# Optimization experiments

Hardware: AMD Instinct MI355X
Metric: run time of the kernel (lower is better)

The kernel has to match this reference:

```python
"""Interleaved hybrid decoder trunk: RWKV-7 time mixing and DeepSeek-style sparse attention
(lightning indexer + top-k gathered MLA/MQA attention with a shared T5 relative bias), each
followed by a causal depthwise-conv gated FFN, with DeepNorm post-LayerNorm residuals.

Input  x: (BATCH, SEQ, D_MODEL) float32.
Output   : (BATCH, SEQ, D_MODEL).
Layer i uses mixer (i mod 2): even layers RWKV-7, odd layers DSA. All mixing is causal.
"""
import math
import jax, jax.numpy as jnp
from jax import lax

D_MODEL = 1024
BATCH = 32
SEQ = 2048
DEPTH = 4

N_MIXERS = 2
RWKV_HEAD = 64
RWKV_HEADS = D_MODEL // RWKV_HEAD
DECAY_LORA = 64
AAA_LORA = 64
MV_LORA = 32
GATE_LORA = 160
GN_EPS = 64e-5
N_RWKV_BRANCHES = 6
ATT_HEADS = 16
QK_HEAD = 64
V_HEAD = 64
Q_LORA = 256
KV_LORA = 128
IDX_HEADS = 8
IDX_DIM = 64
TOPK_MAX = 256
Q_BLOCK = 128
DSA_IN = Q_LORA + KV_LORA + IDX_DIM + IDX_HEADS
REL_BUCKETS = 32
REL_MAX_DIST = 128
D_FF = 2816
CONV_W = 3
DN_ALPHA = (2 * DEPTH) ** 0.25
DN_BETA = (8 * DEPTH) ** -0.25
LN_EPS = 1e-5


def layer_norm(x, g, b, eps=LN_EPS):
    xf = x.astype(jnp.float32)
    mu = xf.mean(-1, keepdims=True)
    var = jnp.square(xf - mu).mean(-1, keepdims=True)
    return ((xf - mu) * lax.rsqrt(var + eps) * g + b).astype(x.dtype)


def rms_norm(x, g, eps=1e-6):
    xf = x.astype(jnp.float32)
    return (xf * lax.rsqrt(jnp.square(xf).mean(-1, keepdims=True) + eps) * g).astype(x.dtype)


def token_shift(x):
    return jnp.pad(x, ((0, 0), (1, 0), (0, 0)))[:, :-1]


def t5_bucket(dist):
    n = jnp.maximum(dist, 0)
    max_exact = REL_BUCKETS // 2
    nf = jnp.maximum(n, 1).astype(jnp.float32)
    large = max_exact + (jnp.log(nf / max_exact) / math.log(REL_MAX_DIST / max_exact)
                         * (REL_BUCKETS - max_exact)).astype(jnp.int32)
    large = jnp.minimum(large, REL_BUCKETS - 1)
    return jnp.where(n < max_exact, n, large)


def _wkv7_step(state, inp):
    r_t, w_t, k_t, v_t, a_t, b_t = inp
    sa = jnp.einsum('bhvk,bhk->bhv', state, a_t)
    state = (state * w_t[:, :, None, :] + sa[..., None] * b_t[:, :, None, :]
             + v_t[..., None] * k_t[:, :, None, :])
    y = jnp.einsum('bhvk,bhk->bhv', state, r_t)
    return state, y


def rwkv7_time_mix(x, v_first, vres, mix, w_rkv, w0, w1, w2, a0, a1, a2, g1, g2,
                   k_k, k_a, r_k, lnx_g, lnx_b, w_o):
    B, S, D = x.shape
    H, N = RWKV_HEADS, RWKV_HEAD
    f32 = jnp.float32
    xx = token_shift(x) - x
    xm = x[None] + xx[None] * mix[:, None, None, :]
    r, k, v = jnp.einsum('nbsd,nde->nbse', xm[:3], w_rkv)
    xv, xw, xa, xg = xm[2], xm[3], xm[4], xm[5]
    w_log = -jax.nn.softplus(-(w0 + jnp.tanh(xw @ w1) @ w2)) - 0.5
    decay = jnp.exp(-jnp.exp(w_log.astype(f32)))
    if vres is None:
        v_first = v
    else:
        v0, v1, v2 = vres
        v = v + (v_first - v) * jax.nn.sigmoid(v0 + (xv @ v1) @ v2)
    a = jax.nn.sigmoid(a0 + (xa @ a1) @ a2)
    g = jax.nn.sigmoid(xg @ g1) @ g2
    heads = lambda t: t.reshape(B, S, H, N)
    kk = heads(k * k_k).astype(f32)
    kk = kk / jnp.maximum(jnp.sqrt(jnp.sum(kk * kk, -1, keepdims=True)), 1e-12)
    k = k * (1 + (a - 1) * k_a)
    rh, kh, vh, ah = heads(r), heads(k), heads(v), heads(a)
    tm = lambda t: jnp.moveaxis(t.astype(f32), 1, 0)
    xs = (tm(rh), tm(heads(decay)), tm(kh), tm(vh), tm(-kk), tm(kk * ah.astype(f32)))
    state0 = jnp.zeros((B, H, N, N), f32)
    _, y = lax.scan(_wkv7_step, state0, xs)
    y = jnp.moveaxis(y, 0, 1)
    mu = y.mean(-1, keepdims=True)
    var = jnp.square(y - mu).mean(-1, keepdims=True)
    y = ((y - mu) * lax.rsqrt(var + GN_EPS)).reshape(B, S, D) * lnx_g + lnx_b
    bonus = jnp.sum(rh * kh * r_k, -1, keepdims=True) * vh
    y = (y.astype(x.dtype) + bonus.reshape(B, S, D)) * g
    return y @ w_o, v_first


def dsa_attention(x, w_in, q_norm_g, kv_norm_g, w_uq, w_uk, w_uv, w_qidx, kidx_g, kidx_b,
                  rel_bias, w_o):
    B, S, D = x.shape
    H = ATT_HEADS
    topk = min(TOPK_MAX, S // 4)
    h = x @ w_in
    c_q, c_kv, k_idx, w_idx = jnp.split(
        h, [Q_LORA, Q_LORA + KV_LORA, Q_LORA + KV_LORA + IDX_DIM], axis=-1)
    c_q = rms_norm(c_q, q_norm_g)
    c_kv = rms_norm(c_kv, kv_norm_g)
    q = (c_q @ w_uq).reshape(B, S, H, QK_HEAD)
    q_idx = (c_q @ w_qidx).reshape(B, S, IDX_HEADS, IDX_DIM)
    k_idx = layer_norm(k_idx, kidx_g, kidx_b)
    w_idx = w_idx * (IDX_HEADS ** -0.5 * IDX_DIM ** -0.5)
    nb = S // Q_BLOCK
    blk = lambda t: jnp.swapaxes(t.reshape((B, nb, Q_BLOCK) + t.shape[2:]), 0, 1)
    starts = jnp.arange(nb, dtype=jnp.int32) * Q_BLOCK
    key_pos = jnp.arange(S, dtype=jnp.int32)
    qk_scale = QK_HEAD ** -0.5

    def block(args):
        q_b, qi_b, wi_b, t0 = args
        t_pos = t0 + jnp.arange(Q_BLOCK, dtype=jnp.int32)
        s_idx = jnp.einsum('bthd,bsd->bths', qi_b, k_idx)
        score = jnp.einsum('bths,bth->bts', jax.nn.relu(s_idx), wi_b).astype(jnp.float32)
        causal = key_pos[None, :] <= t_pos[:, None]
        score = jnp.where(causal[None], score, -jnp.inf)
        _, sel = lax.top_k(score, topk)
        kv_sel = jax.vmap(lambda c, i: c[i])(c_kv, sel)
        q_abs = jnp.einsum('bthd,hdc->bthc', q_b, w_uk)
        logits = jnp.einsum('bthc,btkc->bhtk', q_abs, kv_sel).astype(jnp.float32) * qk_scale
        dist = t_pos[None, :, None] - sel
        bias = rel_bias[t5_bucket(dist)].astype(jnp.float32)
        logits = logits + jnp.moveaxis(bias, -1, 1)
        logits = jnp.where((dist >= 0)[:, None], logits, -jnp.inf)
        p = jax.nn.softmax(logits, axis=-1).astype(x.dtype)
        o_lat = jnp.einsum('bhtk,btkc->bthc', p, kv_sel)
        o = jnp.einsum('bthc,hcv->bthv', o_lat, w_uv)
        return o.reshape(B, Q_BLOCK, H * V_HEAD)

    o = lax.map(block, (blk(q), blk(q_idx), blk(w_idx), starts))
    o = jnp.swapaxes(o, 0, 1).reshape(B, S, H * V_HEAD)
    return o @ w_o


def conv_ffn(x, w_up, conv_w, conv_b, w_down):
    S = x.shape[1]
    u = x @ w_up
    up = jnp.pad(u, ((0, 0), (CONV_W - 1, 0), (0, 0)))
    u = sum(up[:, j:j + S] * conv_w[j] for j in range(CONV_W)) + conv_b
    gate, val = jnp.split(u, 2, axis=-1)
    return (jax.nn.silu(gate) * val) @ w_down


def setup_inputs(seed: int = 0) -> dict:
    key = jax.random.key(seed)
    ks = iter(jax.random.split(key, 64))
    f32 = jnp.float32
    n = lambda shape, scale: scale * jax.random.normal(next(ks), shape, f32)
    D, H, N = D_MODEL, RWKV_HEADS, RWKV_HEAD
    n_rwkv = (DEPTH + 1) // 2
    n_dsa = DEPTH // 2
    n_vres = max(n_rwkv - 1, 0)
    return {
        "x": n((BATCH, SEQ, D), 1.0),
        "ln_g": 1.0 + n((DEPTH, 2, D), 0.02),
        "ln_b": n((DEPTH, 2, D), 0.02),
        "rwkv_mix": jax.random.uniform(next(ks), (n_rwkv, N_RWKV_BRANCHES, D), f32),
        "rwkv_w_rkv": n((n_rwkv, 3, D, D), D ** -0.5),
        "rwkv_w0": -1.5 + n((n_rwkv, D), 1.0),
        "rwkv_w1": n((n_rwkv, D, DECAY_LORA), D ** -0.5),
        "rwkv_w2": n((n_rwkv, DECAY_LORA, D), 0.5 * DECAY_LORA ** -0.5),
        "rwkv_a0": n((n_rwkv, D), 0.1),
        "rwkv_a1": n((n_rwkv, D, AAA_LORA), D ** -0.5),
        "rwkv_a2": n((n_rwkv, AAA_LORA, D), 0.5 * AAA_LORA ** -0.5),
        "rwkv_v0": n((n_vres, D), 0.1),
        "rwkv_v1": n((n_vres, D, MV_LORA), D ** -0.5),
        "rwkv_v2": n((n_vres, MV_LORA, D), 0.5 * MV_LORA ** -0.5),
        "rwkv_g1": n((n_rwkv, D, GATE_LORA), D ** -0.5),
        "rwkv_g2": n((n_rwkv, GATE_LORA, D), GATE_LORA ** -0.5),
        "rwkv_k_k": 0.85 + n((n_rwkv, D), 0.05),
        "rwkv_k_a": 1.0 + n((n_rwkv, D), 0.05),
        "rwkv_r_k": n((n_rwkv, H, N), 0.1),
        "rwkv_lnx_g": 1.0 + n((n_rwkv, D), 0.02),
        "rwkv_lnx_b": n((n_rwkv, D), 0.02),
        "rwkv_w_o": n((n_rwkv, D, D), DN_BETA * D ** -0.5),
        "dsa_w_in": n((n_dsa, D, DSA_IN), D ** -0.5),
        "dsa_q_norm_g": 1.0 + n((n_dsa, Q_LORA), 0.02),
        "dsa_kv_norm_g": 1.0 + n((n_dsa, KV_LORA), 0.02),
        "dsa_w_uq": n((n_dsa, Q_LORA, ATT_HEADS * QK_HEAD), Q_LORA ** -0.5),
        "dsa_w_uk": n((n_dsa, ATT_HEADS, QK_HEAD, KV_LORA), KV_LORA ** -0.5),
        "dsa_w_uv": n((n_dsa, ATT_HEADS, KV_LORA, V_HEAD), KV_LORA ** -0.5),
        "dsa_w_qidx": n((n_dsa, Q_LORA, IDX_HEADS * IDX_DIM), Q_LORA ** -0.5),
        "dsa_kidx_g": 1.0 + n((n_dsa, IDX_DIM), 0.02),
        "dsa_kidx_b": n((n_dsa, IDX_DIM), 0.02),
        "dsa_w_o": n((n_dsa, ATT_HEADS * V_HEAD, D), DN_BETA * (ATT_HEADS * V_HEAD) ** -0.5),
        "rel_bias": n((REL_BUCKETS, ATT_HEADS), 0.5),
        "ffn_w_up": n((DEPTH, D, 2 * D_FF), D ** -0.5),
        "ffn_conv_w": n((DEPTH, CONV_W, 2 * D_FF), CONV_W ** -0.5),
        "ffn_conv_b": n((DEPTH, 2 * D_FF), 0.02),
        "ffn_w_down": n((DEPTH, D_FF, D), DN_BETA * D_FF ** -0.5),
    }


def reference(x, ln_g, ln_b, rwkv_mix, rwkv_w_rkv, rwkv_w0, rwkv_w1, rwkv_w2, rwkv_a0, rwkv_a1,
              rwkv_a2, rwkv_v0, rwkv_v1, rwkv_v2, rwkv_g1, rwkv_g2, rwkv_k_k, rwkv_k_a, rwkv_r_k,
              rwkv_lnx_g, rwkv_lnx_b, rwkv_w_o, dsa_w_in, dsa_q_norm_g, dsa_kv_norm_g, dsa_w_uq,
              dsa_w_uk, dsa_w_uv, dsa_w_qidx, dsa_kidx_g, dsa_kidx_b, dsa_w_o, rel_bias,
              ffn_w_up, ffn_conv_w, ffn_conv_b, ffn_w_down):
    v_first = None
    for i in range(DEPTH):
        j = i // N_MIXERS
        if i % N_MIXERS == 0:
            vres = None if j == 0 else (rwkv_v0[j - 1], rwkv_v1[j - 1], rwkv_v2[j - 1])
            h, v_first = rwkv7_time_mix(
                x, v_first, vres, rwkv_mix[j], rwkv_w_rkv[j], rwkv_w0[j], rwkv_w1[j], rwkv_w2[j],
                rwkv_a0[j], rwkv_a1[j], rwkv_a2[j], rwkv_g1[j], rwkv_g2[j], rwkv_k_k[j],
                rwkv_k_a[j], rwkv_r_k[j], rwkv_lnx_g[j], rwkv_lnx_b[j], rwkv_w_o[j])
        else:
            h = dsa_attention(
                x, dsa_w_in[j], dsa_q_norm_g[j], dsa_kv_norm_g[j], dsa_w_uq[j], dsa_w_uk[j],
                dsa_w_uv[j], dsa_w_qidx[j], dsa_kidx_g[j], dsa_kidx_b[j], rel_bias, dsa_w_o[j])
        x = layer_norm(DN_ALPHA * x + h, ln_g[i, 0], ln_b[i, 0])
        f = conv_ffn(x, ffn_w_up[i], ffn_conv_w[i], ffn_conv_b[i], ffn_w_down[i])
        x = layer_norm(DN_ALPHA * x + f, ln_g[i, 1], ln_b[i, 1])
    return x
```

## Files before the change

kernel.hip:

```cpp
#include <hip/hip_runtime.h>
#include <hip/hip_cooperative_groups.h>
#include <cstdio>
namespace cg = cooperative_groups;

constexpr int EXTRA_SYNC = 0;
#ifndef SINGLE_LAUNCH
#define SINGLE_LAUNCH 1
#endif

#define LAS __attribute__((address_space(3)))
typedef _Float16 h16;
typedef _Float16 h16x8 __attribute__((ext_vector_type(8)));
typedef _Float16 h16x4 __attribute__((ext_vector_type(4)));
typedef _Float16 h16x2 __attribute__((ext_vector_type(2)));
typedef float f32x4 __attribute__((ext_vector_type(4)));
typedef float f32x2 __attribute__((ext_vector_type(2)));
typedef unsigned u32x4 __attribute__((ext_vector_type(4)));
typedef unsigned u32x2 __attribute__((ext_vector_type(2)));

constexpr int DM = 1024, SEQ = 2048, NBATCH = 32, MTOK = NBATCH * SEQ;
constexpr int DFF = 2816;
constexpr size_t MiB = (size_t)1 << 20;
constexpr float DN_ALPHA = 1.6817928305074290f;
constexpr int LDS_BYTES = 147456;

constexpr size_t OFF_W = 0;
constexpr size_t OFF_X16 = 118 * MiB;
constexpr size_t OFF_VF = 247 * MiB;
constexpr size_t OFF_R = 375 * MiB;
constexpr size_t WS_NEED = 952 * MiB;
constexpr size_t R_R16 = OFF_R, R_K16 = OFF_R + 128 * MiB, R_V16 = OFF_R + 256 * MiB, R_G16 = OFF_R + 384 * MiB, R_HACT = OFF_R + 512 * MiB;
constexpr size_t F_U16 = OFF_R, F_ACT = OFF_R + 352 * MiB;
constexpr size_t D_HIN = OFF_R, D_O16 = OFF_R, D_QABS = OFF_R + 128 * MiB, D_QIDX = OFF_R + 384 * MiB, D_CQ = OFF_R + 448 * MiB,
                 D_CKV = OFF_R + 480 * MiB, D_CKVT = OFF_R + 496 * MiB, D_KIDX = OFF_R + 512 * MiB, D_WIDX = OFF_R + 520 * MiB, D_MASK = OFF_R + 522 * MiB;

struct Params {
    const float* in[37];
    unsigned char* ws;
    float* out;
    int ph_lo, ph_hi;
    unsigned char prog[64];
};

enum { K_PREP = 0, K_R1, K_R2, K_R3, K_R4, K_LN, K_F1, K_F2, K_F3, K_D1, K_D2, K_D3, K_D4, K_D5, K_D6, K_R0 };
enum { E_RPROJ = 0, E_LORA2, E_RESID, E_ST16, E_ST32, E_QPROJ };

__device__ __forceinline__ size_t xrow(int row) { return (size_t)(row >> 11) * 2049 + 1 + (row & 2047); }
__device__ __forceinline__ unsigned pk2(float a, float b) { h16x2 h = {(h16)a, (h16)b}; return __builtin_bit_cast(unsigned, h); }
__device__ __forceinline__ u32x4 pack8(f32x4 a, f32x4 b) { u32x4 w; w.x = pk2(a[0], a[1]); w.y = pk2(a[2], a[3]); w.z = pk2(b[0], b[1]); w.w = pk2(b[2], b[3]); return w; }
__device__ __forceinline__ void unpack8(u32x4 w, float* f) {
    h16x8 h = __builtin_bit_cast(h16x8, w);
#pragma unroll
    for (int i = 0; i < 8; ++i) f[i] = (float)h[i];
}
__device__ __forceinline__ float sigmoidf_(float x) { return 1.0f / (1.0f + __expf(-x)); }
__device__ __forceinline__ float wave_sum(float v) {
#pragma unroll
    for (int o = 32; o > 0; o >>= 1) v += __shfl_xor(v, o);
    return v;
}
#define WSYNC() asm volatile("s_waitcnt vmcnt(0) lgkmcnt(0)" ::: "memory")
__device__ __forceinline__ int opaque_tid() { int t = threadIdx.x; asm volatile("" : "+v"(t)); return t; }

namespace pg8 {
constexpr int BM = 256, BK = 64, HALF = 128, HTB = HALF * BK * 2, STAGE_BYTES = 8 * HTB, NXCD = 8, WGM = 8;
__device__ __forceinline__ int lds_byte(int r, int c) { const int st = (r >> 4) * 2 + (c >> 5), rr = r & 15, cc = c & 31, ob = rr * 64 + cc * 2; return st * 1024 + (ob ^ (((ob >> 9) & 1) << 5)); }
__device__ __forceinline__ void stage_rc(int b, int& R, int& C) { const int st = b / 1024, sb = b % 1024, swz = sb ^ (((sb >> 9) & 1) << 5); R = (st >> 1) * 16 + swz / 64; C = (st & 1) * 32 + (swz % 64) / 2; }
__device__ __forceinline__ int perm32(int rho) { const int n = rho >> 4, i = rho & 15; return 8 * (i >> 2) + 4 * n + (i & 3); }
struct Unit { int pm, pn; };
struct Gemm { const h16* A; const h16* A2; const h16* Bt; int M, N, K, lda, amode, pm0; };
struct StaticOrder {
    int nM, nN, nwg, G, c;
    __device__ void init(int M, int N, int G_, int c_) { nM = M / BM; nN = N / BM; nwg = nM * nN; G = G_; c = c_; }
    __device__ bool next(int i, Unit& u) const {
        const long L = (long)i * G + c; if (L >= nwg) return false;
        int wgid = (int)L; { const int q = nwg / NXCD, r = nwg % NXCD, xcd = wgid % NXCD, off = wgid / NXCD; wgid = (xcd < r ? xcd * (q + 1) : r * (q + 1) + (xcd - r) * q) + off; }
        const int nig = WGM * nN, gid = wgid / nig, fm = gid * WGM, gsz = (nM - fm) < WGM ? (nM - fm) : WGM;
        u.pm = fm + ((wgid % nig) % gsz); u.pn = (wgid % nig) / gsz; return true;
    }
};

struct Epi {
    int mode, pm0, j, pnoff;
    unsigned char* ws; float* out; const float* bias0; const float* bias1; const float* bias2;
    __device__ __forceinline__ void operator()(const f32x4 (&acc)[2][2][4][2], const Unit& u, int wr, int wc, int fr, int fq) const {
        const int rowl0 = u.pm * BM + wr * 64 + fr;
        const int colt = u.pn * BM + wc * 32 + 8 * fq;
        if (mode == E_RESID) {
            u32x4 xr[2][4][2];
#pragma unroll
            for (int ai = 0; ai < 2; ++ai)
#pragma unroll
                for (int m = 0; m < 4; ++m) {
                    const int rowg = rowl0 + ai * HALF + m * 16 + pm0 * BM;
                    const h16* xp = (const h16*)(ws + OFF_X16) + xrow(rowg) * 1024 + colt;
#pragma unroll
                    for (int bj = 0; bj < 2; ++bj) xr[ai][m][bj] = *(const u32x4*)(xp + bj * HALF);
                }
#pragma unroll
            for (int ai = 0; ai < 2; ++ai)
#pragma unroll
                for (int m = 0; m < 4; ++m) {
                    const int rowg = rowl0 + ai * HALF + m * 16 + pm0 * BM;
                    float* dp0 = out + (size_t)rowg * 1024 + colt;
#pragma unroll
                    for (int bj = 0; bj < 2; ++bj) {
                        float xf[8]; unpack8(xr[ai][m][bj], xf);
                        const f32x4 v0 = acc[ai][bj][m][0], v1 = acc[ai][bj][m][1];
                        f32x4 r0, r1;
#pragma unroll
                        for (int jj = 0; jj < 4; ++jj) { r0[jj] = DN_ALPHA * xf[jj] + v0[jj]; r1[jj] = DN_ALPHA * xf[4 + jj] + v1[jj]; }
                        float* dp = dp0 + bj * HALF;
                        *(f32x4*)dp = r0; *(f32x4*)(dp + 4) = r1;
                    }
                }
            return;
        }
        if (mode == E_LORA2 && (u.pn >> 2) == 3) {
            const int c0 = colt & 1023;
#pragma unroll
            for (int ai = 0; ai < 2; ++ai) {
                u32x4 lv[4][2], lf[4][2];
#pragma unroll
                for (int m = 0; m < 4; ++m) {
                    const size_t off = (size_t)(rowl0 + ai * HALF + m * 16 + pm0 * BM) * 1024 + c0;
#pragma unroll
                    for (int bj = 0; bj < 2; ++bj) { lv[m][bj] = *(const u32x4*)((const h16*)(ws + R_V16) + off + bj * HALF); lf[m][bj] = *(const u32x4*)((const h16*)(ws + OFF_VF) + off + bj * HALF); }
                }
#pragma unroll
                for (int m = 0; m < 4; ++m) {
                    const size_t off = (size_t)(rowl0 + ai * HALF + m * 16 + pm0 * BM) * 1024 + c0;
#pragma unroll
                    for (int bj = 0; bj < 2; ++bj) {
                        const int c = c0 + bj * HALF;
                        const f32x4 ba = *(const f32x4*)(bias2 + c), bb = *(const f32x4*)(bias2 + c + 4);
                        float vv[8], vf8[8]; unpack8(lv[m][bj], vv); unpack8(lf[m][bj], vf8);
                        f32x4 v0 = acc[ai][bj][m][0], v1 = acc[ai][bj][m][1];
#pragma unroll
                        for (int jj = 0; jj < 4; ++jj) {
                            v0[jj] = vv[jj] + (vf8[jj] - vv[jj]) * sigmoidf_(v0[jj] + ba[jj]);
                            v1[jj] = vv[4 + jj] + (vf8[4 + jj] - vv[4 + jj]) * sigmoidf_(v1[jj] + bb[jj]);
                        }
                        *(u32x4*)((h16*)(ws + R_V16) + off + bj * HALF) = pack8(v0, v1);
                    }
                }
            }
            return;
        }
#pragma unroll
        for (int ai = 0; ai < 2; ++ai)
#pragma unroll
            for (int m = 0; m < 4; ++m) {
                const int rowl = rowl0 + ai * HALF + m * 16;
                const int rowg = rowl + pm0 * BM;
#pragma unroll
                for (int bj = 0; bj < 2; ++bj) {
                    const int col = colt + bj * HALF;
                    f32x4 v0 = acc[ai][bj][m][0], v1 = acc[ai][bj][m][1];
                    if (mode == E_RPROJ) {
                        if (pnoff == 0) {
                            h16* dst = (h16*)(ws + (u.pn < 4 ? R_R16 : (u.pn < 8 ? R_K16 : (j == 0 ? OFF_VF : R_V16))));
                            *(u32x4*)(dst + (size_t)rowg * 1024 + (col & 1023)) = pack8(v0, v1);
                        } else if (col < 384) {
                            const int hc = col;
                            if (hc < 64) {
#pragma unroll
                                for (int jj = 0; jj < 4; ++jj) { v0[jj] = tanhf(v0[jj]); v1[jj] = tanhf(v1[jj]); }
                            } else if (hc >= 160) {
#pragma unroll
                                for (int jj = 0; jj < 4; ++jj) { v0[jj] = sigmoidf_(v0[jj]); v1[jj] = sigmoidf_(v1[jj]); }
                            }
                            *(u32x4*)((h16*)(ws + R_HACT) + (size_t)rowg * 384 + hc) = pack8(v0, v1);
                        }
                    } else if (mode == E_LORA2) {
                        const int grp = u.pn >> 2, c = col & 1023;
                        const size_t off = (size_t)rowg * 1024 + c;
                        if (grp == 0) {
                            const f32x4 ba = *(const f32x4*)(bias0 + c), bb = *(const f32x4*)(bias0 + c + 4);
#pragma unroll
                            for (int jj = 0; jj < 4; ++jj) { v0[jj] = sigmoidf_(v0[jj] + ba[jj]) * 0.6065306597f; v1[jj] = sigmoidf_(v1[jj] + bb[jj]) * 0.6065306597f; }
                            *(u32x4*)((h16*)out + off) = pack8(v0, v1);
                        } else if (grp == 1) {
                            const f32x4 ba = *(const f32x4*)(bias1 + c), bb = *(const f32x4*)(bias1 + c + 4);
#pragma unroll
                            for (int jj = 0; jj < 4; ++jj) { v0[jj] = sigmoidf_(v0[jj] + ba[jj]); v1[jj] = sigmoidf_(v1[jj] + bb[jj]); }
                            *(u32x4*)((h16*)out + (size_t)MTOK * 1024 + off) = pack8(v0, v1);
                        } else {
                            *(u32x4*)((h16*)(ws + R_G16) + off) = pack8(v0, v1);
                        }
                    } else if (mode == E_ST16) {
                        *(u32x4*)((h16*)(ws + F_U16) + (size_t)rowl * 5632 + col) = pack8(v0, v1);
                    } else if (mode == E_ST32) {
                        float* dp = (float*)(ws + D_HIN) + (size_t)rowg * 512 + col;
                        *(f32x4*)dp = v0; *(f32x4*)(dp + 4) = v1;
                    } else {
                        if (u.pn < 8) *(u32x4*)((h16*)(ws + D_QABS) + (size_t)rowg * 2048 + col) = pack8(v0, v1);
// ... 163 lines not shown
__device__ __forceinline__ h16* w_ffn_dn(unsigned char* ws, int i) { return w_ffn_up(ws, i) + (size_t)11 * MiB / 2; }
__device__ __forceinline__ h16* w_dsa_in(unsigned char* ws, int j) { return (h16*)(ws + OFF_W) + 54 * MiB + (size_t)j * (5 * MiB / 2); }
__device__ __forceinline__ h16* w_dsa_q(unsigned char* ws, int j) { return w_dsa_in(ws, j) + MiB / 2; }
__device__ __forceinline__ h16* w_dsa_uvt(unsigned char* ws, int j) { return w_dsa_in(ws, j) + 5 * MiB / 4; }
__device__ __forceinline__ h16* w_dsa_o(unsigned char* ws, int j) { return w_dsa_in(ws, j) + 3 * MiB / 2; }

__device__ __forceinline__ void prep_phase(const Params& p, unsigned char* smem) {
    const int tid = opaque_tid();
    const size_t gtid = (size_t)blockIdx.x * 512 + tid, nth = (size_t)gridDim.x * 512;
    h16* x16 = (h16*)(p.ws + OFF_X16);
    for (size_t idx = gtid; idx < (size_t)MTOK * 128; idx += nth) {
        const int row = (int)(idx >> 7), c8 = (int)(idx & 127) * 8;
        const float* sp = p.in[0] + (size_t)row * 1024 + c8;
        const f32x4 a = *(const f32x4*)sp, b = *(const f32x4*)(sp + 4);
        *(u32x4*)(x16 + xrow(row) * 1024 + c8) = pack8(a, b);
    }
    for (size_t idx = gtid; idx < (size_t)NBATCH * 128; idx += nth) {
        const int b = (int)(idx >> 7), c8 = (int)(idx & 127) * 8;
        unsigned z = 0u; asm volatile("" : "+v"(z));
        *(u32x4*)(x16 + (size_t)b * 2049 * 1024 + c8) = (u32x4){z, z, z, z};
    }
    for (size_t idx = gtid; idx < (size_t)2 * 2048 * 256; idx += nth) {
        const int j = (int)(idx >> 19), rem = (int)(idx & 524287), n = rem >> 8, q = rem & 255, h = n >> 7, c = n & 127;
        const float* uq = p.in[25] + (size_t)j * 256 * 1024 + (size_t)q * 1024 + h * 64;
        const float* uk = p.in[26] + (size_t)j * 16 * 64 * 128 + (size_t)h * 64 * 128 + c;
        float s = 0.f;
        for (int d = 0; d < 64; ++d) s += uq[d] * uk[d * 128];
        w_dsa_q(p.ws, j)[(size_t)n * 256 + q] = (h16)(s * 0.18033688011112042f);
    }
    for (size_t idx = gtid; idx < (size_t)2 * 16 * 64 * 128; idx += nth) {
        const int j = (int)(idx >> 17), rem = (int)(idx & 131071), h = rem >> 13, n = (rem >> 7) & 63, k = rem & 127;
        w_dsa_uvt(p.ws, j)[(size_t)(h * 64 + n) * 128 + k] = (h16)p.in[27][(size_t)((j * 16 + h) * 128 + k) * 64 + n];
    }
    float* tile = (float*)smem;
    for (int id = 0; id < 42; ++id) {
        const TJob J = get_job(p, id);
        const int tk = J.ldd >> 6, tn = (J.N + 63) >> 6, ntile = tk * tn;
        for (int tix = blockIdx.x; tix < ntile; tix += gridDim.x) {
            const int k0 = (tix % tk) * 64, n0 = (tix / tk) * 64;
#pragma unroll
            for (int i = 0; i < 8; ++i) {
                const int k = i * 8 + (tid >> 6), n = tid & 63, kk = k0 + k, nn = n0 + n;
                float v = 0.f;
                if (nn < J.N && J.mode != 2) {
                    if (J.mode == 1) { const int ks = kk & 1023; const float mx = J.mix[ks]; v = J.src[(size_t)ks * J.ld + nn] * (kk < 1024 ? 1.0f - mx : mx); }
                    else if (kk >= J.koff && kk < J.koff + J.K) v = J.src[(size_t)(kk - J.koff) * J.ld + nn];
                }
                tile[k * 65 + n] = v;
            }
            __syncthreads();
#pragma unroll
            for (int i = 0; i < 8; ++i) {
                const int n = i * 8 + (tid >> 6), k = tid & 63, nn = n0 + n;
                if (nn < J.N) J.dst[(size_t)nn * J.ldd + k0 + k] = (h16)tile[k * 65 + n];
            }
            __syncthreads();
        }
    }
}

__device__ __forceinline__ void wave_sum4(float (&v)[4]) {
#pragma unroll
    for (int o = 32; o > 0; o >>= 1) {
        float t[4];
#pragma unroll
        for (int k = 0; k < 4; ++k) t[k] = __shfl_xor(v[k], o);
#pragma unroll
        for (int k = 0; k < 4; ++k) v[k] += t[k];
    }
}
__device__ __forceinline__ void ln_phase(const Params& p, const float* g, const float* b, bool final_out) {
    const int tid = opaque_tid();
    const int lane = tid & 63, wave = tid >> 6;
    float* tb = p.out;
    h16* x16 = (h16*)(p.ws + OFF_X16);
    f32x4 gg[4], bb[4];
#pragma unroll
    for (int i = 0; i < 4; ++i) { gg[i] = *(const f32x4*)(g + i * 256 + lane * 4); bb[i] = *(const f32x4*)(b + i * 256 + lane * 4); }
    for (int rowb = (blockIdx.x * 8 + wave) * 4; rowb < MTOK; rowb += gridDim.x * 32) {
        f32x4 v[4][4];
        float s[4];
#pragma unroll
        for (int k = 0; k < 4; ++k) {
            const float* rp = tb + (size_t)(rowb + k) * 1024;
            s[k] = 0.f;
#pragma unroll
            for (int i = 0; i < 4; ++i) { v[k][i] = *(const f32x4*)(rp + i * 256 + lane * 4); s[k] += (v[k][i][0] + v[k][i][1]) + (v[k][i][2] + v[k][i][3]); }
        }
        wave_sum4(s);
        float q[4];
#pragma unroll
        for (int k = 0; k < 4; ++k) {
            s[k] *= (1.0f / 1024.0f); q[k] = 0.f;
#pragma unroll
            for (int i = 0; i < 4; ++i)
#pragma unroll
                for (int jj = 0; jj < 4; ++jj) { const float d = v[k][i][jj] - s[k]; q[k] += d * d; }
        }
        wave_sum4(q);
#pragma unroll
        for (int k = 0; k < 4; ++k) {
            const float rstd = rsqrtf(q[k] * (1.0f / 1024.0f) + 1e-5f);
            const int row = rowb + k;
#pragma unroll
            for (int i = 0; i < 4; ++i) {
                f32x4 y;
#pragma unroll
                for (int jj = 0; jj < 4; ++jj) y[jj] = (v[k][i][jj] - s[k]) * rstd * gg[i][jj] + bb[i][jj];
                if (final_out) *(f32x4*)(tb + (size_t)row * 1024 + i * 256 + lane * 4) = y;
                else { u32x2 w; w.x = pk2(y[0], y[1]); w.y = pk2(y[2], y[3]); *(u32x2*)(x16 + xrow(row) * 1024 + i * 256 + lane * 4) = w; }
            }
        }
    }
}

__device__ __forceinline__ void conv_phase(const Params& p, int layer) {
    const h16* u = (const h16*)(p.ws + F_U16);
    h16* act = (h16*)(p.ws + F_ACT);
    const float* cw = p.in[34] + (size_t)layer * 3 * 5632;
    const float* cb = p.in[35] + (size_t)layer * 5632;
    const size_t gtid = (size_t)blockIdx.x * 512 + opaque_tid(), nth = (size_t)gridDim.x * 512;
    const size_t ntask = (size_t)2048 * 352;
    for (size_t task = gtid; task < ntask; task += nth) {
        const int cgp = (int)(task % 352), rc = (int)(task / 352), f = cgp * 8, r0 = rc * 16;
        float wg[3][8], wv[3][8], bg[8], bv[8];
#pragma unroll
        for (int jj = 0; jj < 3; ++jj)
#pragma unroll
            for (int hlf = 0; hlf < 2; ++hlf) {
                const f32x4 a = *(const f32x4*)(cw + jj * 5632 + f + hlf * 4), c = *(const f32x4*)(cw + jj * 5632 + DFF + f + hlf * 4);
#pragma unroll
                for (int e = 0; e < 4; ++e) { wg[jj][hlf * 4 + e] = a[e]; wv[jj][hlf * 4 + e] = c[e]; }
            }
#pragma unroll
        for (int hlf = 0; hlf < 2; ++hlf) {
            const f32x4 a = *(const f32x4*)(cb + f + hlf * 4), c = *(const f32x4*)(cb + DFF + f + hlf * 4);
#pragma unroll
            for (int e = 0; e < 4; ++e) { bg[hlf * 4 + e] = a[e]; bv[hlf * 4 + e] = c[e]; }
        }
        float g2[8], g1[8], v2[8], v1[8];
#pragma unroll
        for (int e = 0; e < 8; ++e) { g2[e] = 0.f; g1[e] = 0.f; v2[e] = 0.f; v1[e] = 0.f; }
        if ((r0 & 2047) != 0) {
            unpack8(*(const u32x4*)(u + (size_t)(r0 - 2) * 5632 + f), g2); unpack8(*(const u32x4*)(u + (size_t)(r0 - 1) * 5632 + f), g1);
            unpack8(*(const u32x4*)(u + (size_t)(r0 - 2) * 5632 + DFF + f), v2); unpack8(*(const u32x4*)(u + (size_t)(r0 - 1) * 5632 + DFF + f), v1);
        }
#pragma unroll 1
        for (int i0 = 0; i0 < 16; i0 += 4) {
            u32x4 lg[4], lv[4];
#pragma unroll
            for (int i = 0; i < 4; ++i) { const size_t ro = (size_t)(r0 + i0 + i) * 5632; lg[i] = *(const u32x4*)(u + ro + f); lv[i] = *(const u32x4*)(u + ro + DFF + f); }
#pragma unroll
            for (int i = 0; i < 4; ++i) {
                float g0[8], v0[8], o[8];
                unpack8(lg[i], g0); unpack8(lv[i], v0);
#pragma unroll
                for (int e = 0; e < 8; ++e) {
                    const float G = wg[0][e] * g2[e] + wg[1][e] * g1[e] + wg[2][e] * g0[e] + bg[e];
                    const float V = wv[0][e] * v2[e] + wv[1][e] * v1[e] + wv[2][e] * v0[e] + bv[e];
                    o[e] = G * sigmoidf_(G) * V;
                    g2[e] = g1[e]; g1[e] = g0[e]; v2[e] = v1[e]; v1[e] = v0[e];
                }
                *(u32x4*)(act + (size_t)(r0 + i0 + i) * DFF + f) = pack8((f32x4){o[0], o[1], o[2], o[3]}, (f32x4){o[4], o[5], o[6], o[7]});
            }
        }
    }
}

__device__ __forceinline__ void mix_phase(const Params& p, int j) {
    const h16* x16 = (const h16*)(p.ws + OFF_X16);
// ... 216 lines not shown
#pragma unroll
                for (int kk = 0; kk < 2; ++kk) qf[h][kk] = *(const h16x8*)(qidx + (size_t)(row0 + r) * 512 + h * 64 + kk * 32 + q * 8);
                wq[h] = widx[(size_t)(row0 + r) * 8 + h];
            }
            for (int kt = wave; kt < nkt; kt += 16) {
                const bool two = (kt + 8 < nkt);
                const int s0 = kt * 16, s1 = two ? s0 + 128 : s0;
                const h16* kp = kidx + (size_t)(b * 2048 + s0 + r) * 64 + q * 8;
                const h16* kp1 = kidx + (size_t)(b * 2048 + s1 + r) * 64 + q * 8;
                const h16x8 k0 = *(const h16x8*)kp, k1 = *(const h16x8*)(kp + 32), k2 = *(const h16x8*)kp1, k3 = *(const h16x8*)(kp1 + 32);
                f32x4 sc = {0.f, 0.f, 0.f, 0.f}, sd = {0.f, 0.f, 0.f, 0.f};
#pragma unroll
                for (int h = 0; h < 8; ++h) {
                    f32x4 acc = {0.f, 0.f, 0.f, 0.f}, acd = {0.f, 0.f, 0.f, 0.f};
                    acc = __builtin_amdgcn_mfma_f32_16x16x32_f16(k0, qf[h][0], acc, 0, 0, 0);
                    acd = __builtin_amdgcn_mfma_f32_16x16x32_f16(k2, qf[h][0], acd, 0, 0, 0);
                    acc = __builtin_amdgcn_mfma_f32_16x16x32_f16(k1, qf[h][1], acc, 0, 0, 0);
                    acd = __builtin_amdgcn_mfma_f32_16x16x32_f16(k3, qf[h][1], acd, 0, 0, 0);
#pragma unroll
                    for (int jj = 0; jj < 4; ++jj) { sc[jj] += fmaxf(acc[jj], 0.f) * wq[h]; sd[jj] += fmaxf(acd[jj], 0.f) * wq[h]; }
                }
                *(f32x4*)(SC + r * ROWP + s0 + q * 4) = sc;
                if (two) *(f32x4*)(SC + r * ROWP + s1 + q * 4) = sd;
            }
        }
        __syncthreads();
        for (int qq = 0; qq < 2; ++qq) {
            const int ql = wave * 2 + qq, t = t0 + ql;
            const float* srow = SC + ql * ROWP;
            const int ni = (t >> 6) + 1;
            unsigned u[32];
#pragma unroll
            for (int i = 0; i < 32; ++i) {
                u[i] = 0u;
                if (i < ni) { const int s = i * 64 + lane; if (s <= t) u[i] = fkey(srow[s]); }
            }
            unsigned myw = 0u;
            if (t < 256) {
#pragma unroll
                for (int i = 0; i < 32; ++i) { const unsigned long long sm = __ballot(u[i] != 0u); if ((lane >> 1) == i) myw = (lane & 1) ? (unsigned)(sm >> 32) : (unsigned)sm; }
            } else {
                unsigned T = 0u;
                for (int bit = 31; bit >= 0; --bit) {
                    const unsigned cand = T | (1u << bit);
                    int c0 = 0, c1 = 0;
                    if (ni <= 16) {
#pragma unroll
                        for (int i = 0; i < 16; i += 2) { c0 += (u[i] >= cand) ? 1 : 0; c1 += (u[i + 1] >= cand) ? 1 : 0; }
                    } else {
#pragma unroll
                        for (int i = 0; i < 32; i += 2) { c0 += (u[i] >= cand) ? 1 : 0; c1 += (u[i + 1] >= cand) ? 1 : 0; }
                    }
                    int c = c0 + c1;
                    c += __builtin_amdgcn_update_dpp(0, c, 0xB1, 0xF, 0xF, true);
                    c += __builtin_amdgcn_update_dpp(0, c, 0x4E, 0xF, 0xF, true);
                    c += __builtin_amdgcn_update_dpp(0, c, 0x141, 0xF, 0xF, true);
                    c += __builtin_amdgcn_update_dpp(0, c, 0x140, 0xF, 0xF, true);
                    const int cnt = __builtin_amdgcn_readlane(c, 0) + __builtin_amdgcn_readlane(c, 16) + __builtin_amdgcn_readlane(c, 32) + __builtin_amdgcn_readlane(c, 48);
                    if (cnt >= 256) T = cand;
                }
                int cgt = 0;
#pragma unroll
                for (int i = 0; i < 32; ++i) if (i < ni) cgt += __popcll(__ballot(u[i] > T));
                const int need = 256 - cgt;
                int running = 0;
                const unsigned long long lt = (lane == 0) ? 0ull : (~0ull >> (64 - lane));
#pragma unroll
                for (int i = 0; i < 32; ++i) {
                    if (i < ni) {
                        const unsigned long long eq = __ballot(u[i] == T);
                        const int rank = running + __popcll(eq & lt);
                        const unsigned long long sm = __ballot(u[i] > T || (u[i] == T && rank < need));
                        running += __popcll(eq);
                        if ((lane >> 1) == i) myw = (lane & 1) ? (unsigned)(sm >> 32) : (unsigned)sm;
                    }
                }
            }
            maskb[(size_t)(row0 + ql) * 64 + lane] = myw;
        }
        __syncthreads();
    }
}

constexpr int AT_KROW = 272, AT_VROW = 144, AT_KBYTES = 64 * AT_KROW, AT_VBYTES = 128 * AT_VROW, AT_STAGE = AT_KBYTES + AT_VBYTES, AT_BL = 2 * AT_STAGE, AT_QL = AT_BL + 16 * 132 * 4;
static_assert(AT_QL + 65536 <= LDS_BYTES, "attention LDS");
__device__ __forceinline__ void dsa_attn_phase(const Params& p, int j, unsigned char* smem) {
    const int tid = opaque_tid(), wave = tid >> 6, lane = tid & 63, r = lane & 15, q = lane >> 4;
    float* BL = (float*)(smem + AT_BL);
    for (int idx = tid; idx < 16 * 129; idx += 512) {
        const int h = idx / 129, d = idx % 129;
        int bk = d;
        if (d >= 16) { bk = 16 + (int)(logf((float)d * (1.0f / 16.0f)) / 2.0794415416798357f * 16.0f); bk = bk > 31 ? 31 : bk; }
        BL[h * 132 + d] = p.in[32][bk * 16 + h] * 1.4426950408889634f;
    }
    __syncthreads();
    const h16* qabs = (const h16*)(p.ws + D_QABS);
    const h16* ckv = (const h16*)(p.ws + D_CKV);
    const h16* ckvt = (const h16*)(p.ws + D_CKVT);
    const unsigned* maskb = (const unsigned*)(p.ws + D_MASK);
    h16* o16 = (h16*)(p.ws + D_O16);
    const h16* wuvt = w_dsa_uvt(p.ws, j);
    const float NINF = -__builtin_inff();
    const int krow0 = tid >> 4, kcc = tid & 15, vrow0 = tid >> 3, vcc = tid & 7;
    for (int qi = blockIdx.x, it = 0; qi < MTOK / 16; qi += gridDim.x, ++it) {
        const int qt = (it & 1) ? ((qi & ~127) | (127 - (qi & 127))) : qi;
        const int row0 = qt * 16, b = row0 >> 11, t0 = row0 & 2047, nst = (t0 + 16 + 63) >> 6, tq = t0 + r;
        const h16* kg = ckv + (size_t)(b * 2048) * 128;
        const h16* vg = ckvt + (size_t)(b * 128) * 2048;
        u32x4 sk[2], sv[2];
#pragma unroll
        for (int i = 0; i < 2; ++i) {
            sk[i] = *(const u32x4*)(kg + (size_t)(krow0 + i * 32) * 128 + kcc * 8);
            sv[i] = *(const u32x4*)(vg + (size_t)(vrow0 + i * 64) * 2048 + vcc * 8);
        }
        unsigned char* QL = smem + AT_QL + wave * 8192 + lane * 16;
        {
            h16x8 qtmp[8];
#pragma unroll
            for (int f = 0; f < 8; ++f) qtmp[f] = *(const h16x8*)(qabs + (size_t)(row0 + r) * 2048 + (2 * wave + (f >> 2)) * 128 + (f & 3) * 32 + q * 8);
#pragma unroll
            for (int f = 0; f < 8; ++f) *(h16x8*)(QL + f * 1024) = qtmp[f];
        }
        f32x4 O[2][8];
#pragma unroll
        for (int hh = 0; hh < 2; ++hh)
#pragma unroll
            for (int dt = 0; dt < 8; ++dt) O[hh][dt] = (f32x4){0.f, 0.f, 0.f, 0.f};
        float mrun[2] = {NINF, NINF}, lrun[2] = {0.f, 0.f};
#pragma unroll
        for (int i = 0; i < 2; ++i) {
            *(u32x4*)(smem + (krow0 + i * 32) * AT_KROW + kcc * 16) = sk[i];
            *(u32x4*)(smem + AT_KBYTES + (vrow0 + i * 64) * AT_VROW + vcc * 16) = sv[i];
        }
        u32x2 mwn = *(const u32x2*)(maskb + (size_t)(row0 + r) * 64);
        __syncthreads();
        for (int st = 0; st < nst; ++st) {
            const int s0 = st * 64;
            const unsigned char* Kb = smem + (st & 1) * AT_STAGE;
            const unsigned char* Vb = Kb + AT_KBYTES;
            const u32x2 mw2 = mwn;
            if (st + 1 < nst) mwn = *(const u32x2*)(maskb + (size_t)(row0 + r) * 64 + st * 2 + 2);
            if (st + 1 < nst) {
#pragma unroll
                for (int i = 0; i < 2; ++i) {
                    sk[i] = *(const u32x4*)(kg + (size_t)(s0 + 64 + krow0 + i * 32) * 128 + kcc * 8);
                    sv[i] = *(const u32x4*)(vg + (size_t)(vrow0 + i * 64) * 2048 + s0 + 64 + vcc * 8);
                }
            }
#pragma nounroll
            for (int hf = 0; hf < 2; ++hf) {
                const unsigned mwq = (hf ? mw2.y : mw2.x) >> (q * 4);
                const bool far = (s0 + hf * 32 + 31 + 128 <= t0);
                f32x4 sc[2][2];
                {
                    h16x8 qf[2][4], kf[2][4];
#pragma unroll
                    for (int f = 0; f < 8; ++f) qf[f >> 2][f & 3] = *(const h16x8*)(QL + f * 1024);
#pragma unroll
                    for (int tt = 0; tt < 2; ++tt)
#pragma unroll
                        for (int kk = 0; kk < 4; ++kk) kf[tt][kk] = *(const h16x8*)(Kb + (hf * 32 + tt * 16 + r) * AT_KROW + kk * 64 + q * 16);
                    __builtin_amdgcn_sched_barrier(0);
#pragma unroll
                    for (int tt = 0; tt < 2; ++tt)
#pragma unroll
                        for (int hh = 0; hh < 2; ++hh) {
                            f32x4 acc = {0.f, 0.f, 0.f, 0.f};
#pragma unroll
                            for (int kk = 0; kk < 4; ++kk) acc = __builtin_amdgcn_mfma_f32_16x16x32_f16(kf[tt][kk], qf[hh][kk], acc, 0, 0, 0);
                            sc[hh][tt] = acc;
                        }
                    __builtin_amdgcn_sched_barrier(0);
                }
                h16x4 vlo[8], vhi[8];
#pragma unroll
                for (int dt = 0; dt < 4; ++dt) {
                    const unsigned char* vp = Vb + (dt * 16 + r) * AT_VROW + (hf * 32 + q * 4) * 2;
                    vlo[dt] = *(const h16x4*)vp; vhi[dt] = *(const h16x4*)(vp + 32);
                }
                __builtin_amdgcn_sched_barrier(0);
                h16x8 pf[2]; float alpha[2];
#pragma unroll
                for (int hh = 0; hh < 2; ++hh) {
                    const int h = 2 * wave + hh;
                    float x[8]; float mx = NINF;
                    if (far) {
                        const float cb = BL[h * 132 + 128];
#pragma unroll
                        for (int tt = 0; tt < 2; ++tt)
#pragma unroll
                            for (int jj = 0; jj < 4; ++jj) {
                                const float xv = ((mwq >> (tt * 16 + jj)) & 1u) ? sc[hh][tt][jj] + cb : NINF;
                                x[tt * 4 + jj] = xv; mx = fmaxf(mx, xv);
                            }
                    } else {
#pragma unroll
                        for (int tt = 0; tt < 2; ++tt)
#pragma unroll
                            for (int jj = 0; jj < 4; ++jj) {
                                const int kix = tt * 16 + q * 4 + jj;
                                int dist = tq - (s0 + hf * 32 + kix); dist = dist < 0 ? 0 : (dist > 128 ? 128 : dist);
                                const float v = sc[hh][tt][jj] + BL[h * 132 + dist];
                                const float xv = ((mwq >> (tt * 16 + jj)) & 1u) ? v : NINF;
                                x[tt * 4 + jj] = xv; mx = fmaxf(mx, xv);
                            }
                    }
                    mx = fmaxf(mx, __shfl_xor(mx, 16)); mx = fmaxf(mx, __shfl_xor(mx, 32));
                    const float mnew = fmaxf(mrun[hh], mx);
                    const float mref = (mnew == NINF) ? 0.f : mnew;
                    alpha[hh] = __builtin_amdgcn_exp2f(mrun[hh] - mref);
                    mrun[hh] = mnew;
                    float ps = 0.f;
#pragma unroll
                    for (int i = 0; i < 8; ++i) { const float pv = __builtin_amdgcn_exp2f(x[i] - mref); ps += pv; pf[hh][i] = (h16)pv; }
                    lrun[hh] = lrun[hh] * alpha[hh] + ps;
                }
                __builtin_amdgcn_sched_barrier(0);
#pragma unroll
                for (int dt = 4; dt < 8; ++dt) {
                    const unsigned char* vp = Vb + (dt * 16 + r) * AT_VROW + (hf * 32 + q * 4) * 2;
                    vlo[dt] = *(const h16x4*)vp; vhi[dt] = *(const h16x4*)(vp + 32);
                }
                const bool resc = __ballot(alpha[0] != 1.0f || alpha[1] != 1.0f) != 0ull;
                if (resc) {
#pragma unroll
                    for (int dt = 0; dt < 8; ++dt) { O[0][dt] *= alpha[0]; O[1][dt] *= alpha[1]; }
                }
#pragma unroll
                for (int dt = 0; dt < 8; ++dt) {
                    const h16x8 vf = {vlo[dt][0], vlo[dt][1], vlo[dt][2], vlo[dt][3], vhi[dt][0], vhi[dt][1], vhi[dt][2], vhi[dt][3]};
#pragma unroll
                    for (int hh = 0; hh < 2; ++hh) O[hh][dt] = __builtin_amdgcn_mfma_f32_16x16x32_f16(vf, pf[hh], O[hh][dt], 0, 0, 0);
                }
                __builtin_amdgcn_sched_barrier(0);
            }
            if (st + 1 < nst) {
                unsigned char* Kn = smem + ((st + 1) & 1) * AT_STAGE;
#pragma unroll
                for (int i = 0; i < 2; ++i) {
                    *(u32x4*)(Kn + (krow0 + i * 32) * AT_KROW + kcc * 16) = sk[i];
                    *(u32x4*)(Kn + AT_KBYTES + (vrow0 + i * 64) * AT_VROW + vcc * 16) = sv[i];
                }
            }
            __syncthreads();
        }
#pragma unroll
        for (int hh = 0; hh < 2; ++hh) {
            const int h = 2 * wave + hh;
            float lt = lrun[hh]; lt += __shfl_xor(lt, 16); lt += __shfl_xor(lt, 32);
            const float inv = 1.0f / lt;
            h16x8 b8[4];
#pragma unroll
            for (int kk = 0; kk < 4; ++kk)
#pragma unroll
                for (int i = 0; i < 4; ++i) { b8[kk][i] = (h16)(O[hh][2 * kk][i] * inv); b8[kk][4 + i] = (h16)(O[hh][2 * kk + 1][i] * inv); }
#pragma unroll
            for (int vp2 = 0; vp2 < 2; ++vp2) {
                h16x4 alo[2][4], ahi[2][4];
#pragma unroll
                for (int v2 = 0; v2 < 2; ++v2)
#pragma unroll
                    for (int kk = 0; kk < 4; ++kk) {
                        const h16* ap = wuvt + (size_t)(h * 64 + (vp2 * 2 + v2) * 16 + r) * 128 + kk * 32 + q * 4;
                        alo[v2][kk] = *(const h16x4*)ap; ahi[v2][kk] = *(const h16x4*)(ap + 16);
                    }
                __builtin_amdgcn_sched_barrier(0);
#pragma unroll
                for (int v2 = 0; v2 < 2; ++v2) {
                    const int vt = vp2 * 2 + v2;
                    f32x4 acc = {0.f, 0.f, 0.f, 0.f};
#pragma unroll
                    for (int kk = 0; kk < 4; ++kk) {
                        const h16x8 a8 = {alo[v2][kk][0], alo[v2][kk][1], alo[v2][kk][2], alo[v2][kk][3], ahi[v2][kk][0], ahi[v2][kk][1], ahi[v2][kk][2], ahi[v2][kk][3]};
                        acc = __builtin_amdgcn_mfma_f32_16x16x32_f16(a8, b8[kk], acc, 0, 0, 0);
                    }
                    u32x2 w; w.x = pk2(acc[0], acc[1]); w.y = pk2(acc[2], acc[3]);
                    *(u32x2*)(o16 + (size_t)(row0 + r) * 1024 + h * 64 + vt * 16 + q * 4) = w;
                }
                __builtin_amdgcn_sched_barrier(0);
            }
            __builtin_amdgcn_sched_barrier(0);
        }
    }
    __syncthreads();
}

constexpr size_t OFF_BAR = 951 * MiB;
__device__ __forceinline__ void grid_bar(unsigned* ctr, unsigned& target, unsigned nblk) {
    asm volatile("s_waitcnt vmcnt(0) lgkmcnt(0)" ::: "memory");
    __syncthreads();
    target += nblk;
    if (threadIdx.x == 0) {
        __builtin_amdgcn_fence(__ATOMIC_RELEASE, "agent");
        asm volatile("s_waitcnt vmcnt(0)" ::: "memory");
        __hip_atomic_fetch_add(ctr, 1u, __ATOMIC_RELAXED, __HIP_MEMORY_SCOPE_AGENT);
        while (__hip_atomic_load(ctr, __ATOMIC_RELAXED, __HIP_MEMORY_SCOPE_AGENT) < target) __builtin_amdgcn_s_sleep(1);
        __builtin_amdgcn_fence(__ATOMIC_ACQUIRE, "agent");
        asm volatile("s_waitcnt vmcnt(0)" ::: "memory");
    }
    __syncthreads();
}

__global__ void __launch_bounds__(512) mega_fwd(Params p) {
    extern __shared__ __attribute__((aligned(16))) unsigned char smem[];
    cg::grid_group grid = cg::this_grid();
    unsigned char* ws = p.ws;
    h16* x16 = (h16*)(ws + OFF_X16);
    unsigned* barctr = (unsigned*)(ws + OFF_BAR);
    unsigned bar_target = 0u;
    for (int ph = p.ph_lo; ph < p.ph_hi; ++ph) {
        const unsigned e = p.prog[ph];
        const int kind = e & 15, L = (e >> 4) & 3, sub = (e >> 6) & 1, j = L >> 1;
        const int nrep = 1 + (int)(e >> 7);
        for (int rep = 0; rep < nrep; ++rep) {
        if (rep) grid_bar(barctr, bar_target, gridDim.x);
        const bool isgemm = (kind == K_R1 || kind == K_R2 || kind == K_R4 || kind == K_F1 || kind == K_F3 || kind == K_D1 || kind == K_D3 || kind == K_D6);
        if (isgemm) {
            const int ngemm = (kind == K_R1) ? 2 : 1;
            for (int gi = 0; gi < ngemm; ++gi) {
            pg8::Gemm g; pg8::Epi E;
            g.M = MTOK; g.N = 1024; g.K = 1024; g.lda = 1024; g.amode = 0; g.pm0 = 0; g.A = x16; g.A2 = x16; g.Bt = x16;
            E.mode = E_RESID; E.pm0 = 0; E.j = j; E.pnoff = 0; E.ws = ws; E.out = p.out; E.bias0 = p.in[5] + j * 1024; E.bias1 = p.in[8] + j * 1024; E.bias2 = p.in[11];
            if (kind == K_R1) {
                E.mode = E_RPROJ;
                if (gi == 0) { g.A = (const h16*)p.out; g.A2 = (const h16*)(ws + R_G16); g.Bt = w_rwkv_big(ws, j); g.N = 3072; g.amode = 2; }
                else { g.Bt = w_rwkv_l1(ws, j); g.N = 512; g.K = 2048; g.amode = 1; E.pnoff = 12; }
            } else if (kind == K_R2) {
                g.A = (const h16*)(ws + R_HACT); g.Bt = w_rwkv_l2(ws, j); g.N = (j == 0) ? 3072 : 4096; g.K = 384; g.lda = 384; E.mode = E_LORA2;
            } else if (kind == K_R4) {
                g.A = (const h16*)(ws + (j == 0 ? R_V16 : OFF_VF)); g.Bt = w_rwkv_o(ws, j);
            } else if (kind == K_F1) {
                g.Bt = w_ffn_up(ws, L); g.M = MTOK / 2; g.N = 5632; g.amode = 1; g.pm0 = sub * 128; E.mode = E_ST16;
            } else if (kind == K_F3) {
                g.A = (const h16*)(ws + F_ACT); g.Bt = w_ffn_dn(ws, L); g.M = MTOK / 2; g.K = 2816; g.lda = 2816; E.pm0 = sub * 128;
            } else if (kind == K_D1) {
                g.Bt = w_dsa_in(ws, j); g.N = 512; g.amode = 1; E.mode = E_ST32;
            } else if (kind == K_D3) {
                g.A = (const h16*)(ws + D_CQ); g.Bt = w_dsa_q(ws, j); g.N = 2560; g.K = 256; g.lda = 256; E.mode = E_QPROJ;
            } else {
                g.A = (const h16*)(ws + D_O16); g.Bt = w_dsa_o(ws, j);
            }
            pg8::StaticOrder S; S.init(g.M, g.N, (int)gridDim.x, (int)blockIdx.x);
#ifndef NO_GEMM
            pg8::gemm_phase((LAS unsigned char*)smem, g, S, E);
#endif
            }
        } else if (kind == K_PREP) {
#ifndef NO_PREP
            prep_phase(p, smem);
#endif
        } else if (kind == K_R0) {
            mix_phase(p, j);
        } else if (kind == K_R3) {
#ifndef NO_SCAN
            scan_phase(p, j, smem);
#endif
        } else if (kind == K_LN) {
#ifndef NO_LN
            ln_phase(p, p.in[1] + (L * 2 + sub) * 1024, p.in[2] + (L * 2 + sub) * 1024, L == 3 && sub == 1);
#endif
        } else if (kind == K_F2) {
#ifndef NO_CONV
            conv_phase(p, L);
#endif
        } else if (kind == K_D2) {
#ifndef NO_NORM
            dsa_norm_phase(p, j, smem);
#endif
        } else if (kind == K_D4) {
#ifndef NO_INDEX
            dsa_index_phase(p, smem);
#endif
        } else if (kind == K_D5) {
#ifndef NO_ATTN
            dsa_attn_phase(p, j, smem);
#endif
        }
        }
        if (ph + 1 < p.ph_hi) { if (ph == p.ph_lo) grid.sync(); else grid_bar(barctr, bar_target, gridDim.x); for (int xs = 0; xs < EXTRA_SYNC; ++xs) grid_bar(barctr, bar_target, gridDim.x); }
    }
}

extern "C" void kernel_launch(void* const* d_in, const int* in_sizes, int n_in, void* d_out, int out_size, void* d_ws, size_t ws_size, hipStream_t stream) {
    static int grid_blocks = 0;
    if (grid_blocks == 0) {
        if (n_in != 37 || ws_size < WS_NEED || out_size != MTOK * DM) { fprintf(stderr, "kernel_launch: unexpected problem (n_in %d ws %zu out %d)\n", n_in, ws_size, out_size); grid_blocks = -1; return; }
        int dev = 0, cus = 0, per_cu = 0;
        hipGetDevice(&dev);
        hipDeviceGetAttribute(&cus, hipDeviceAttributeMultiprocessorCount, dev);
        if (hipFuncSetAttribute((const void*)mega_fwd, hipFuncAttributeMaxDynamicSharedMemorySize, LDS_BYTES) != hipSuccess) { fprintf(stderr, "kernel_launch: hipFuncSetAttribute failed\n"); grid_blocks = -1; return; }
        hipOccupancyMaxActiveBlocksPerMultiprocessor(&per_cu, (const void*)mega_fwd, 512, LDS_BYTES);
        if (per_cu < 1) { fprintf(stderr, "kernel_launch: occupancy query says %d blocks/CU\n", per_cu); per_cu = 1; }
        (void)hipGetLastError();
        grid_blocks = cus * per_cu;
        fprintf(stderr, "kernel_launch: grid %d (cus %d x %d)\n", grid_blocks, cus, per_cu);
    }
    if (grid_blocks < 0) return;
    Params p{};
    for (int i = 0; i < 37; ++i) p.in[i] = (const float*)d_in[i];
    p.ws = (unsigned char*)d_ws; p.out = (float*)d_out;
    int np = 0;
    constexpr unsigned PROBE_MASK = 0u;
    auto add = [&](int kind, int L, int sub) { p.prog[np++] = (unsigned char)(kind | (L << 4) | (sub << 6) | ((((PROBE_MASK >> kind) & 1u) && !(kind == K_LN && L == 3 && sub == 1)) ? 128 : 0)); };
    add(K_PREP, 0, 0);
    for (int L = 0; L < 4; ++L) {
// ... 20 lines not shown
```

Measured before the change: 18.01 ms.

## Store intermediate residual sums in fp16 and use permlane swaps for reductions

```diff
diff --git a/kernel.hip b/kernel.hip
--- a/kernel.hip
+++ b/kernel.hip
@@ -81,7 +81,7 @@
 };
 
 struct Epi {
-    int mode, pm0, j, pnoff;
+    int mode, pm0, j, pnoff, fin;
     unsigned char* ws; float* out; const float* bias0; const float* bias1; const float* bias2;
     __device__ __forceinline__ void operator()(const f32x4 (&acc)[2][2][4][2], const Unit& u, int wr, int wc, int fr, int fq) const {
         const int rowl0 = u.pm * BM + wr * 64 + fr;
@@ -103,6 +103,7 @@
                 for (int m = 0; m < 4; ++m) {
                     const int rowg = rowl0 + ai * HALF + m * 16 + pm0 * BM;
                     float* dp0 = out + (size_t)rowg * 1024 + colt;
+                    h16* hp0 = (h16*)out + (size_t)rowg * 1024 + colt;
 #pragma unroll
                     for (int bj = 0; bj < 2; ++bj) {
                         float xf[8]; unpack8(xr[ai][m][bj], xf);
@@ -110,8 +111,8 @@
                         f32x4 r0, r1;
 #pragma unroll
                         for (int jj = 0; jj < 4; ++jj) { r0[jj] = DN_ALPHA * xf[jj] + v0[jj]; r1[jj] = DN_ALPHA * xf[4 + jj] + v1[jj]; }
-                        float* dp = dp0 + bj * HALF;
-                        *(f32x4*)dp = r0; *(f32x4*)(dp + 4) = r1;
+                        if (fin) { float* dp = dp0 + bj * HALF; *(f32x4*)dp = r0; *(f32x4*)(dp + 4) = r1; }
+                        else *(u32x4*)(hp0 + bj * HALF) = pack8(r0, r1);
                     }
                 }
             return;
@@ -441,10 +442,18 @@
         float s[4];
 #pragma unroll
         for (int k = 0; k < 4; ++k) {
-            const float* rp = tb + (size_t)(rowb + k) * 1024;
             s[k] = 0.f;
-#pragma unroll
-            for (int i = 0; i < 4; ++i) { v[k][i] = *(const f32x4*)(rp + i * 256 + lane * 4); s[k] += (v[k][i][0] + v[k][i][1]) + (v[k][i][2] + v[k][i][3]); }
+            if (final_out) {
+                const float* rp = tb + (size_t)(rowb + k) * 1024;
+#pragma unroll
+                for (int i = 0; i < 4; ++i) v[k][i] = *(const f32x4*)(rp + i * 256 + lane * 4);
+            } else {
+                const h16* hp = (const h16*)tb + (size_t)(rowb + k) * 1024;
+#pragma unroll
+                for (int i = 0; i < 4; ++i) { const h16x4 hv = *(const h16x4*)(hp + i * 256 + lane * 4); v[k][i] = (f32x4){(float)hv[0], (float)hv[1], (float)hv[2], (float)hv[3]}; }
+            }
+#pragma unroll
+            for (int i = 0; i < 4; ++i) s[k] += (v[k][i][0] + v[k][i][1]) + (v[k][i][2] + v[k][i][3]);
         }
         wave_sum4(s);
         float q[4];
@@ -827,6 +836,22 @@
     }
 }
 
+__device__ __forceinline__ float xmax_16_32(float x) {
+    const unsigned u = __builtin_bit_cast(unsigned, x);
+    auto r = __builtin_amdgcn_permlane16_swap(u, u, false, false);
+    float m = fmaxf(__builtin_bit_cast(float, (unsigned)r[0]), __builtin_bit_cast(float, (unsigned)r[1]));
+    const unsigned u2 = __builtin_bit_cast(unsigned, m);
+    auto r2 = __builtin_amdgcn_permlane32_swap(u2, u2, false, false);
+    return fmaxf(__builtin_bit_cast(float, (unsigned)r2[0]), __builtin_bit_cast(float, (unsigned)r2[1]));
+}
+__device__ __forceinline__ float xsum_16_32(float x) {
+    const unsigned u = __builtin_bit_cast(unsigned, x);
+    auto r = __builtin_amdgcn_permlane16_swap(u, u, false, false);
+    float m = __builtin_bit_cast(float, (unsigned)r[0]) + __builtin_bit_cast(float, (unsigned)r[1]);
+    const unsigned u2 = __builtin_bit_cast(unsigned, m);
+    auto r2 = __builtin_amdgcn_permlane32_swap(u2, u2, false, false);
+    return __builtin_bit_cast(float, (unsigned)r2[0]) + __builtin_bit_cast(float, (unsigned)r2[1]);
+}
 constexpr int AT_KROW = 272, AT_VROW = 144, AT_KBYTES = 64 * AT_KROW, AT_VBYTES = 128 * AT_VROW, AT_STAGE = AT_KBYTES + AT_VBYTES, AT_BL = 2 * AT_STAGE, AT_QL = AT_BL + 16 * 132 * 4;
 static_assert(AT_QL + 65536 <= LDS_BYTES, "attention LDS");
 __device__ __forceinline__ void dsa_attn_phase(const Params& p, int j, unsigned char* smem) {
@@ -950,7 +975,7 @@
                                 x[tt * 4 + jj] = xv; mx = fmaxf(mx, xv);
                             }
                     }
-                    mx = fmaxf(mx, __shfl_xor(mx, 16)); mx = fmaxf(mx, __shfl_xor(mx, 32));
+                    mx = xmax_16_32(mx);
                     const float mnew = fmaxf(mrun[hh], mx);
                     const float mref = (mnew == NINF) ? 0.f : mnew;
                     alpha[hh] = __builtin_amdgcn_exp2f(mrun[hh] - mref);
@@ -992,7 +1017,7 @@
 #pragma unroll
         for (int hh = 0; hh < 2; ++hh) {
             const int h = 2 * wave + hh;
-            float lt = lrun[hh]; lt += __shfl_xor(lt, 16); lt += __shfl_xor(lt, 32);
+            const float lt = xsum_16_32(lrun[hh]);
             const float inv = 1.0f / lt;
             h16x8 b8[4];
 #pragma unroll
@@ -1065,7 +1090,7 @@
             for (int gi = 0; gi < ngemm; ++gi) {
             pg8::Gemm g; pg8::Epi E;
             g.M = MTOK; g.N = 1024; g.K = 1024; g.lda = 1024; g.amode = 0; g.pm0 = 0; g.A = x16; g.A2 = x16; g.Bt = x16;
-            E.mode = E_RESID; E.pm0 = 0; E.j = j; E.pnoff = 0; E.ws = ws; E.out = p.out; E.bias0 = p.in[5] + j * 1024; E.bias1 = p.in[8] + j * 1024; E.bias2 = p.in[11];
+            E.mode = E_RESID; E.pm0 = 0; E.j = j; E.pnoff = 0; E.fin = (L == 3 && kind == K_F3) ? 1 : 0; E.ws = ws; E.out = p.out; E.bias0 = p.in[5] + j * 1024; E.bias1 = p.in[8] + j * 1024; E.bias2 = p.in[11];
             if (kind == K_R1) {
                 E.mode = E_RPROJ;
                 if (gi == 0) { g.A = (const h16*)p.out; g.A2 = (const h16*)(ws + R_G16); g.Bt = w_rwkv_big(ws, j); g.N = 3072; g.amode = 2; }
```

Measured after the change: 17.53 ms. 1.03x faster.
